# Kernel tuning notes

Measured on AMD Instinct MI355X. Metric: run time of the kernel, lower is better.

Reference implementation:

```python
"""Hybrid decoder layer (Hymba-style parallel head groups) with a macaron FFN pair.

Input  x: (BATCH, SEQ, D_MODEL) float32.
Output y: (BATCH, SEQ, D_MODEL).

N_META learned meta tokens are prepended once before the first layer. Each layer:
  h = h + 1/2 * SwiGLU_1(RMSNorm(h))
  h = h + W_out [ DiffAttn_ALiBi(RMSNorm(h)) ; ForgettingAttn(RMSNorm(h)) ]
  h = h + 1/2 * SwiGLU_2(RMSNorm(h))
then one final RMSNorm; meta-token rows are dropped.
Both attention groups read one combined input projection whose columns are
partitioned into [q_diff | k_diff | v_diff | q_fox | k_fox | v_fox | forget logits].
Both are causal and swept in 128-query blocks; the meta tokens are front-padded
with masked rows so they form their own leading partial block.
"""
import math
import jax, jax.numpy as jnp
from jax import lax
import numpy as np

D_MODEL = 4096
BATCH = 1
SEQ = 8192
DEPTH = 1

N_META = 16
BLOCK = 128
PAD = (-N_META) % BLOCK
HEAD_DIM = 128
DIFF_V_DIM = 2 * HEAD_DIM
DIFF_WIDTH = D_MODEL // 2
FOX_WIDTH = D_MODEL - DIFF_WIDTH
N_DIFF_HEADS = DIFF_WIDTH // DIFF_V_DIM
N_FOX_HEADS = FOX_WIDTH // HEAD_DIM
MIX_WIDTH = DIFF_WIDTH + FOX_WIDTH
D_FF = 256 * ((8 * D_MODEL // 3 + 255) // 256)
SPLIT_SIZES = (DIFF_WIDTH, DIFF_WIDTH, DIFF_WIDTH, FOX_WIDTH, FOX_WIDTH, FOX_WIDTH, N_FOX_HEADS)
IN_COLS = sum(SPLIT_SIZES)
RMS_EPS = 1e-6
SUBLN_EPS = 1e-5
NEG_INF = -1e30


def rms_norm(x, g, eps=RMS_EPS):
    xf = x.astype(jnp.float32)
    y = xf * lax.rsqrt(jnp.mean(xf * xf, axis=-1, keepdims=True) + eps)
    return (y * g.astype(jnp.float32)).astype(x.dtype)


def swiglu(h, w_gate, w_up, w_down):
    return (jax.nn.silu(h @ w_gate) * (h @ w_up)) @ w_down


def alibi_slopes(n):
    return 2.0 ** (-8.0 * jnp.arange(1, n + 1, dtype=jnp.float32) / n)


def hybrid_mixer(h, w_in, b_forget, lambda_q1, lambda_k1, lambda_q2, lambda_k2,
                 subln_gain, w_out, lambda_init):
    B, L, _ = h.shape
    proj = h @ w_in
    proj = jnp.pad(proj, ((0, 0), (PAD, 0), (0, 0)))
    Lp = L + PAD
    n_blocks = Lp // BLOCK
    q_d, k_d, v_d, q_f, k_f, v_f, f_logit = jnp.split(
        proj, np.cumsum(SPLIT_SIZES)[:-1].tolist(), axis=-1)
    q_d = q_d.reshape(B, Lp, N_DIFF_HEADS, 2, HEAD_DIM)
    k_d = k_d.reshape(B, Lp, N_DIFF_HEADS, 2, HEAD_DIM)
    v_d = v_d.reshape(B, Lp, N_DIFF_HEADS, DIFF_V_DIM)
    q_f = q_f.reshape(B, Lp, N_FOX_HEADS, HEAD_DIM)
    k_f = k_f.reshape(B, Lp, N_FOX_HEADS, HEAD_DIM)
    v_f = v_f.reshape(B, Lp, N_FOX_HEADS, HEAD_DIM)

    pos = jnp.arange(Lp)
    key_valid = pos >= PAD
    scale = HEAD_DIM ** -0.5

    log_f = jax.nn.log_sigmoid(f_logit.astype(jnp.float32) + b_forget.astype(jnp.float32))
    log_f = jnp.where(key_valid[None, :, None], log_f, 0.0)
    cum = jnp.swapaxes(jnp.cumsum(log_f, axis=1), 1, 2)

    lam = (jnp.exp(jnp.sum(lambda_q1.astype(jnp.float32) * lambda_k1.astype(jnp.float32)))
           - jnp.exp(jnp.sum(lambda_q2.astype(jnp.float32) * lambda_k2.astype(jnp.float32)))
           + lambda_init)
    slopes = alibi_slopes(N_DIFF_HEADS)

    def block(i):
        start = i * BLOCK
        qpos = start + jnp.arange(BLOCK)
        rel = (qpos[:, None] - pos[None, :]).astype(jnp.float32)
        mask = (rel >= 0) & key_valid[None, :]
        qd = lax.dynamic_slice_in_dim(q_d, start, BLOCK, axis=1)
        s = jnp.einsum('bqhcd,bkhcd->bhcqk', qd, k_d).astype(jnp.float32) * scale
        s = s - slopes[:, None, None, None] * rel
        p = jax.nn.softmax(jnp.where(mask, s, NEG_INF), axis=-1)
        a = (p[:, :, 0] - lam * p[:, :, 1]).astype(v_d.dtype)
        o_d = jnp.einsum('bhqk,bkhe->bqhe', a, v_d)
        qf = lax.dynamic_slice_in_dim(q_f, start, BLOCK, axis=1)
        cq = lax.dynamic_slice_in_dim(cum, start, BLOCK, axis=2)
        s = jnp.einsum('bqhd,bkhd->bhqk', qf, k_f).astype(jnp.float32) * scale
        s = s + cq[..., :, None] - cum[..., None, :]
        p = jax.nn.softmax(jnp.where(mask, s, NEG_INF), axis=-1)
        o_f = jnp.einsum('bhqk,bkhd->bqhd', p.astype(v_f.dtype), v_f)
        return o_d, o_f

    o_d, o_f = lax.map(block, jnp.arange(n_blocks))
    o_d = jnp.moveaxis(o_d, 0, 1).reshape(B, Lp, N_DIFF_HEADS, DIFF_V_DIM)[:, PAD:]
    o_f = jnp.moveaxis(o_f, 0, 1).reshape(B, Lp, N_FOX_HEADS, HEAD_DIM)[:, PAD:]
    o_d = rms_norm(o_d, subln_gain, SUBLN_EPS) * (1.0 - lambda_init)
    o = jnp.concatenate([o_d.reshape(B, L, DIFF_WIDTH), o_f.reshape(B, L, FOX_WIDTH)], axis=-1)
    return o @ w_out


def setup_inputs(seed: int = 0) -> dict:
    key = jax.random.key(seed)
    ks = jax.random.split(key, 20)
    f32 = jnp.float32
    n = lambda k, shape, s: jax.random.normal(k, shape, f32) * s
    gain = lambda k, shape: 1.0 + 0.02 * jax.random.normal(k, shape, f32)
    return {
        'x': jax.random.normal(ks[0], (BATCH, SEQ, D_MODEL), f32),
        'meta_tokens': n(ks[1], (N_META, D_MODEL), 1.0),
        'ffn1_norm': gain(ks[2], (DEPTH, D_MODEL)),
        'ffn1_w_gate': n(ks[3], (DEPTH, D_MODEL, D_FF), D_MODEL ** -0.5),
        'ffn1_w_up': n(ks[4], (DEPTH, D_MODEL, D_FF), D_MODEL ** -0.5),
        'ffn1_w_down': n(ks[5], (DEPTH, D_FF, D_MODEL), D_FF ** -0.5),
        'mix_norm': gain(ks[6], (DEPTH, D_MODEL)),
        'w_in': n(ks[7], (DEPTH, D_MODEL, IN_COLS), D_MODEL ** -0.5),
        'b_forget': n(ks[8], (DEPTH, N_FOX_HEADS), 0.5) + 1.0,
        'lambda_q1': n(ks[9], (DEPTH, HEAD_DIM), 0.1),
        'lambda_k1': n(ks[10], (DEPTH, HEAD_DIM), 0.1),
        'lambda_q2': n(ks[11], (DEPTH, HEAD_DIM), 0.1),
        'lambda_k2': n(ks[12], (DEPTH, HEAD_DIM), 0.1),
        'subln_gain': gain(ks[13], (DEPTH, DIFF_V_DIM)),
        'w_out': n(ks[14], (DEPTH, MIX_WIDTH, D_MODEL), MIX_WIDTH ** -0.5),
        'ffn2_norm': gain(ks[15], (DEPTH, D_MODEL)),
        'ffn2_w_gate': n(ks[16], (DEPTH, D_MODEL, D_FF), D_MODEL ** -0.5),
        'ffn2_w_up': n(ks[17], (DEPTH, D_MODEL, D_FF), D_MODEL ** -0.5),
        'ffn2_w_down': n(ks[18], (DEPTH, D_FF, D_MODEL), D_FF ** -0.5),
        'final_norm': gain(ks[19], (D_MODEL,)),
    }


def reference(x, meta_tokens, ffn1_norm, ffn1_w_gate, ffn1_w_up, ffn1_w_down,
              mix_norm, w_in, b_forget, lambda_q1, lambda_k1, lambda_q2, lambda_k2,
              subln_gain, w_out, ffn2_norm, ffn2_w_gate, ffn2_w_up, ffn2_w_down,
              final_norm):
    B = x.shape[0]
    meta = jnp.broadcast_to(meta_tokens[None].astype(x.dtype), (B, N_META, D_MODEL))
    h = jnp.concatenate([meta, x], axis=1)
    for l in range(DEPTH):
        lambda_init = 0.8 - 0.6 * math.exp(-0.3 * l)
        h = h + 0.5 * swiglu(rms_norm(h, ffn1_norm[l]), ffn1_w_gate[l], ffn1_w_up[l], ffn1_w_down[l])
        h = h + hybrid_mixer(rms_norm(h, mix_norm[l]), w_in[l], b_forget[l],
                             lambda_q1[l], lambda_k1[l], lambda_q2[l], lambda_k2[l],
                             subln_gain[l], w_out[l], lambda_init)
        h = h + 0.5 * swiglu(rms_norm(h, ffn2_norm[l]), ffn2_w_gate[l], ffn2_w_up[l], ffn2_w_down[l])
    return rms_norm(h, final_norm)[:, N_META:]
```

## Files before the change

kernel.hip:

```cpp
#include <hip/hip_runtime.h>
#include <cstdio>
#include <cstdint>
#ifndef MK_N_LAUNCHES
#define MK_N_LAUNCHES 1
#endif
namespace pg8 {
#define PG8_LAS __attribute__((address_space(3)))
typedef unsigned short bf16_t;
typedef short bf16x8 __attribute__((ext_vector_type(8)));
typedef float f32x4 __attribute__((ext_vector_type(4)));
typedef unsigned u32x4 __attribute__((ext_vector_type(4)));
constexpr int BM = 256, BK = 64, HALF = 128, HTB = HALF * BK * 2  , STAGE_BYTES = 8 * HTB, NXCD = 8, WGM = 8;

__host__ __device__ __forceinline__ int lds_byte(int r, int c) { const int st = (r >> 4) * 2 + (c >> 5), rr = r & 15, cc = c & 31, ob = rr * 64 + cc * 2; return st * 1024 + (ob ^ (((ob >> 9) & 1) << 5)); }
__host__ __device__ __forceinline__ void stage_rc(int b, int& R, int& C) { const int st = b / 1024, sb = b % 1024, swz = sb ^ (((sb >> 9) & 1) << 5); R = (st >> 1) * 16 + swz / 64; C = (st & 1) * 32 + (swz % 64) / 2; }
__host__ __device__ __forceinline__ int perm32(int rho) { const int n = rho >> 4, i = rho & 15; return 8 * (i >> 2) + 4 * n + (i & 3); }

struct Unit { int pm, pn; };
struct Gemm { const bf16_t* A; const bf16_t* Bt; int M, N, K; };

struct StaticOrder {
    int nM, nN, nwg, G, c;
    __host__ __device__ void init(int M, int N, int G_, int c_) { nM = M / BM; nN = N / BM; nwg = nM * nN; G = G_; c = c_; }
    __host__ __device__ bool next(int i, Unit& u) const {
// ... 354 lines not shown
    if (NT > 1) { VMW(); SWRITE_H(1); }
    __syncthreads();
#define HALF_STEP(PX0, PX1, mnX, alX, PY0, PY1, alY, t, KB, VB, SB) do {                                                      \
        SBAR(); qkt<KB>(PX0, PX1, K_lds, r32, hi, S.qr, bias_l + KBASE(t));                                                   \
        finishSM(PY0, PY1, alY, l_reg, pa0, pa1, pa2, pa3); SBAR();                                                           \
        if ((t) + 1 < NT) { SLOAD_H(Kh, Vh, KBASE((t) + 1)); SBAR(); }                                                        \
        pv_tile<VB>(o, vb0, pa0, pa1, pa2, pa3); MASKT(PX0, PX1, (t)); partialSM(PX0, PX1, m_reg, mnX, alX);                  \
        __syncthreads();                                                                                                      \
        if ((t) + 1 < NT) { VMW(); SWRITE_H(SB); }                                                                            \
        RESC(alX); __syncthreads(); } while (0)
    for (int t = 1; t + 1 < NT; t += 2) {
        HALF_STEP(pB0, pB1, mnB, alB, pA0, pA1, alA, t, 1, 0, 0);
        HALF_STEP(pA0, pA1, mnA, alA, pB0, pB1, alB, t + 1, 0, 1, 1);
    }
    const bool even = (NT & 1) == 0;
    if (even) { SBAR(); qkt<1>(pB0, pB1, K_lds, r32, hi, S.qr, bias_l + KBASE(NT - 1)); SBAR(); }
    SLOAD_H(nxt.K, nxt.V, kbn); SBAR();
    int tz = threadIdx.x; asm volatile("" : "+v"(tz));
    const int r32b = tz & 31, hib = (tz >> 5) & 1;
    { const bf16* qn = nxt.Q + (unsigned)((wid * QBLK + r32b) * D + hib * 8);
#pragma unroll
    for (int d0 = 0; d0 < 8; ++d0) S.qr[d0] = load8(qn + d0 * 16); }
    SBAR();
    finishSM(pA0, pA1, alA, l_reg, pa0, pa1, pa2, pa3); SBAR();
    pv_tile<0>(o, vb0, pa0, pa1, pa2, pa3);
    if (even) { MASKT(pB0, pB1, NT - 1); partialSM(pB0, pB1, m_reg, mnB, alB); __syncthreads(); RESC(alB);
        finishSM(pB0, pB1, alB, l_reg, pa0, pa1, pa2, pa3); SBAR(); pv_tile<1>(o, vb0, pa0, pa1, pa2, pa3); }
    SBAR(); SEAM_K0();
    if (hi == 0) li_l[r32] = l_reg; asm volatile("s_waitcnt lgkmcnt(0)" ::: "memory");
    float rli[16];
#pragma unroll
    for (int r = 0; r < 16; ++r) rli[r] = __builtin_amdgcn_rcpf(li_l[crow(r, hi)]);
    bf16* Ow = cur.O + (size_t)(wid * QBLK) * OP + (unsigned)(4 * hib * OP + r32b);
#pragma unroll
    for (int r = 0; r < 16; ++r) { const int orow0 = (r & 3) + 8 * (r >> 2);
#pragma unroll
        for (int d0 = 0; d0 < 4; ++d0) { const float v = o[d0][r] * rli[r];
            const float vn = __shfl_xor(v, 1);
            if ((r32b & 1) == 0) *(unsigned*)(Ow + orow0 * OP + d0 * 32) = cvtpk(v, vn); } }
    __syncthreads();
#undef RESC
#undef KBASE
#undef MASKT
#undef SEAM_K0
#undef HALF_STEP
}
#undef ROW
#undef VMW
#undef VMWN
#undef SLOAD_H
#undef SWRITE_HK
#undef SWRITE_HV
#undef SWRITE_H
#undef KSWZ
#undef SBAR
}

constexpr int NWAVES = 8;
constexpr int N_LAUNCHES = MK_N_LAUNCHES;
constexpr int N_PHASES = 13;
constexpr int DM = 4096, SEQ = 8192, NMETA = 16, DFF = 11008, NGU = 2 * DFF, INCOLS = 12304, NQKV = 12288, NIN = 12544, HD = 128;
constexpr int PADF = 240, XR0 = 256, MP = 8448;
constexpr int NCHUNK = 96;
constexpr float RMS_EPS = 1e-6f, SUBLN_EPS = 1e-5f, LAMBDA_INIT = 0.2f;
constexpr float INV_SCALE = 11.313708498984761f;

constexpr size_t MiB = 1u << 20;
constexpr size_t WS_CTL = 0, CTL_ZERO_BYTES = 1 * MiB;
constexpr size_t SZ_WGU = (size_t)NGU * DM * 2, SZ_WD = (size_t)DM * DFF * 2, SZ_WIN = (size_t)NIN * DM * 2, SZ_WOUT = (size_t)DM * DM * 2;
constexpr size_t WS_W1GU = 1 * MiB, WS_W1D = WS_W1GU + SZ_WGU, WS_WIN = WS_W1D + SZ_WD, WS_WOUT = WS_WIN + SZ_WIN, WS_W2GU = WS_WOUT + SZ_WOUT, WS_W2D = WS_W2GU + SZ_WGU;
constexpr size_t WS_H = WS_W2D + SZ_WD;
constexpr size_t WS_XN = WS_H + (size_t)MP * DM * 4;
constexpr size_t WS_BIG = WS_XN + (size_t)MP * DM * 2;
constexpr size_t SZ_BIG = (size_t)NCHUNK * MP * HD * 2;
constexpr size_t WS_O = WS_BIG + SZ_BIG;
constexpr size_t WS_O1 = WS_O + (size_t)MP * DM * 2;
constexpr size_t WS_LOGIT = WS_O1 + (size_t)MP * DM * 2;
constexpr size_t WS_BIAS = WS_LOGIT + (size_t)MP * 16 * 4;
constexpr size_t WS_END = WS_BIAS + (size_t)24 * MP * 4;
static_assert((size_t)MP * DFF * 2 <= SZ_BIG, "FFN hidden fits the shared region");
static_assert(WS_W1GU % 256 == 0 && WS_W1D % 256 == 0 && WS_WIN % 256 == 0 && WS_H % 256 == 0 && WS_XN % 256 == 0 && WS_BIG % 256 == 0 && WS_O % 256 == 0 && WS_LOGIT % 256 == 0 && WS_BIAS % 256 == 0, "alignment");
constexpr int CW_BAR = 4096;
constexpr int CW_QUEUE = 8192;
constexpr int CW_T1Q = 9216, CW_CONVQ = 9280;
constexpr int CW_NORM = 12288;

constexpr int RING_OFF = 0, RING_BYTES = 135168;
constexpr int LDSCTL_OFF = RING_BYTES, MISC_OFF = LDSCTL_OFF + 320;
constexpr int LDS_BYTES = 147456;
static_assert(MISC_OFF + 128 <= LDS_BYTES && att::ATT_LDS_BYTES <= RING_BYTES, "LDS map");

#define GAS __attribute__((address_space(1)))
#define LAS __attribute__((address_space(3)))
typedef unsigned short bf16;
typedef unsigned v4u __attribute__((ext_vector_type(4)));
typedef unsigned v2u __attribute__((ext_vector_type(2)));
typedef float f32x4 __attribute__((ext_vector_type(4)));
typedef GAS unsigned gu32;
#define RLX_AGENT __ATOMIC_RELAXED, __HIP_MEMORY_SCOPE_AGENT
#define LDS_WAIT() asm volatile("s_waitcnt lgkmcnt(0)" ::: "memory")
#define VM_WAIT() asm volatile("s_waitcnt vmcnt(0)" ::: "memory")
__device__ __forceinline__ unsigned f2bf(float f) { unsigned u = __builtin_bit_cast(unsigned, f); return (u + 0x7fffu + ((u >> 16) & 1u)) >> 16; }
__device__ __forceinline__ unsigned pk2(float lo, float hi) { return f2bf(lo) | (f2bf(hi) << 16); }
__device__ __forceinline__ float bf_lo(unsigned w) { return __builtin_bit_cast(float, w << 16); }
__device__ __forceinline__ float bf_hi(unsigned w) { return __builtin_bit_cast(float, w & 0xffff0000u); }
#define XB_TMO      128
#define XB_XCNT(j)  (256  + 64 * (j))
#define XB_XSUB(j)  (1280 + 64 * (j))
#define XB_XGEN(j)  (2304 + 64 * (j))
#define XB_TOP      3328
#define XB_TOPGEN   3392
#define XCD_BAR_WORDS 3456
#define XB_SPIN_CAP (1u << 18)

__device__ __forceinline__ unsigned xb_ld(unsigned* p)              { return __hip_atomic_load(p, __ATOMIC_RELAXED, __HIP_MEMORY_SCOPE_AGENT); }
__device__ __forceinline__ unsigned xb_add(unsigned* p, unsigned v) { return __hip_atomic_fetch_add(p, v, __ATOMIC_RELAXED, __HIP_MEMORY_SCOPE_AGENT); }
__device__ __forceinline__ unsigned xb_xcc_id() { return (unsigned)__builtin_amdgcn_s_getreg((3 << 11) | 20) & 0xFu; }
#define XB_SPIN(cond, bar) do { unsigned _sp = 0; while (cond) { __builtin_amdgcn_s_sleep(1); \
    if ((++_sp & 255u) == 0u) { if (xb_ld(&(bar)[XB_TMO])) break; if (_sp > XB_SPIN_CAP) { atomicAdd(&(bar)[XB_TMO], 1u); break; } } } } while (0)

struct XcdBarrier {
    unsigned* bar; unsigned x;
    volatile LAS unsigned* st;
};

__device__ __forceinline__ XcdBarrier xcd_barrier_post(unsigned* bar, volatile LAS unsigned* st) {
    XcdBarrier b; b.bar = bar; b.x = xb_xcc_id(); b.st = st;
    if (threadIdx.x == 0) (void)xb_add(&bar[XB_XCNT(b.x)], 1u);
    return b;
}
__device__ __forceinline__ void xcd_barrier_complete(unsigned* bar, unsigned x, unsigned& nloc, unsigned& nx) {
    const unsigned G = gridDim.x * gridDim.y * gridDim.z;
    unsigned sum, cnt, mine, sp = 0u;
    for (;;) {
        sum = 0u; cnt = 0u; mine = 0u;
#pragma unroll
        for (unsigned j = 0; j < 16; ++j) { const unsigned c = xb_ld(&bar[XB_XCNT(j)]); sum += c; cnt += (c > 0u) ? 1u : 0u; mine = (j == x) ? c : mine; }
        if (sum == G) break;
        __builtin_amdgcn_s_sleep(1);
        if ((++sp & 255u) == 0u) { if (xb_ld(&bar[XB_TMO])) break; if (sp > XB_SPIN_CAP) { atomicAdd(&bar[XB_TMO], 1u); break; } }
    }
    nloc = mine > 0u ? mine : 1u; nx = cnt > 0u ? cnt : 1u;
}

__device__ __forceinline__ void xcd_barrier(const XcdBarrier& b) {
    asm volatile("s_waitcnt vmcnt(0)" ::: "memory");
    __syncthreads();
    if (threadIdx.x == 0) {
        unsigned* bar = b.bar;
        __builtin_amdgcn_s_waitcnt(0);
        unsigned nloc = b.st[0], nx = b.st[1];
        if (nloc == 0u) { xcd_barrier_complete(bar, b.x, nloc, nx); b.st[0] = nloc; b.st[1] = nx; }
        const unsigned old = xb_add(&bar[XB_XSUB(b.x)], 1u);
        const unsigned gen = old / nloc;
        if (old + 1u == (gen + 1u) * nloc) {
            __builtin_amdgcn_fence(__ATOMIC_RELEASE, "agent");
            asm volatile("s_waitcnt vmcnt(0)" ::: "memory");
            const unsigned og = xb_add(&bar[XB_TOP], 1u);
            const unsigned tg = og / nx;
            if (og + 1u == (tg + 1u) * nx) xb_add(&bar[XB_TOPGEN], 1u);
            else XB_SPIN(xb_ld(&bar[XB_TOPGEN]) == tg, bar);
            __builtin_amdgcn_fence(__ATOMIC_ACQUIRE, "agent");
            xb_add(&bar[XB_XGEN(b.x)], 1u);
            asm volatile("s_waitcnt vmcnt(0)" ::: "memory");
        } else {
            XB_SPIN(xb_ld(&bar[XB_XGEN(b.x)]) == gen, bar);
            __builtin_amdgcn_fence(__ATOMIC_ACQUIRE, "agent");
// ... 79 lines not shown
}


typedef short bf16x8_t __attribute__((ext_vector_type(8)));
__device__ __forceinline__ f32x4 thin16(const bf16* a, const bf16* b, int nsteps) {
    f32x4 acc = {0.f, 0.f, 0.f, 0.f};
    int s = 0;
    for (; s + 16 <= nsteps; s += 16) {
        bf16x8_t av[16], bv[16];
#pragma unroll
        for (int u = 0; u < 16; ++u) { av[u] = *(const GAS bf16x8_t*)(a + (s + u) * 32); bv[u] = *(const GAS bf16x8_t*)(b + (s + u) * 32); }
#pragma unroll
        for (int u = 0; u < 16; ++u) acc = __builtin_amdgcn_mfma_f32_16x16x32_bf16(av[u], bv[u], acc, 0, 0, 0);
    }
    if (s < nsteps) {
        bf16x8_t av[15], bv[15];
#pragma unroll
        for (int u = 0; u < 15; ++u) if (s + u < nsteps) { av[u] = *(const GAS bf16x8_t*)(a + (s + u) * 32); bv[u] = *(const GAS bf16x8_t*)(b + (s + u) * 32); }
#pragma unroll
        for (int u = 0; u < 15; ++u) if (s + u < nsteps) acc = __builtin_amdgcn_mfma_f32_16x16x32_bf16(av[u], bv[u], acc, 0, 0, 0);
    }
    return acc;
}
__device__ __forceinline__ void thin16x2(const bf16* a, const bf16* b0, const bf16* b1, int nsteps, f32x4& acc0, f32x4& acc1) {
    acc0 = (f32x4){0.f, 0.f, 0.f, 0.f}; acc1 = (f32x4){0.f, 0.f, 0.f, 0.f};
    for (int s = 0; s + 8 <= nsteps; s += 8) {
        bf16x8_t av[8], bv[8], cv[8];
#pragma unroll
        for (int u = 0; u < 8; ++u) { av[u] = *(const GAS bf16x8_t*)(a + (s + u) * 32); bv[u] = *(const GAS bf16x8_t*)(b0 + (s + u) * 32); cv[u] = *(const GAS bf16x8_t*)(b1 + (s + u) * 32); }
#pragma unroll
        for (int u = 0; u < 8; ++u) { acc0 = __builtin_amdgcn_mfma_f32_16x16x32_bf16(av[u], bv[u], acc0, 0, 0, 0); acc1 = __builtin_amdgcn_mfma_f32_16x16x32_bf16(av[u], cv[u], acc1, 0, 0, 0); }
    }
}
__device__ __forceinline__ float thin_reduce(LAS float* red, f32x4 acc, int tid, int lane, int wave) {
    *(LAS f32x4*)(red + wave * 256 + lane * 4) = acc;
    __syncthreads();
    float s = 0.f;
    if (tid < 256) {
#pragma unroll
        for (int w = 0; w < 8; ++w) s += red[w * 256 + tid];
    }
    __syncthreads();
    return s;
}
__device__ __forceinline__ int hidden_tid() { int t = threadIdx.x; asm volatile("" : "+v"(t)); return t; }
struct Args { const float* in[20]; float* out; unsigned char* ws; int ph_lo, ph_hi; };

__global__ void __launch_bounds__(NWAVES * 64, 2) hymba_fwd(Args args) {
    extern __shared__ __attribute__((aligned(16))) unsigned char lds[];
    Frame F;
    F.lds = (LAS unsigned char*)lds;
    F.MISC = (volatile LAS unsigned*)(F.lds + MISC_OFF);
    F.tid = threadIdx.x; F.lane = F.tid & 63; F.wave = __builtin_amdgcn_readfirstlane(F.tid >> 6);
    F.G = gridDim.x; { const int bx = blockIdx.x; F.vcu = (F.G % 8 == 0) ? (bx % 8) * (F.G / 8) + bx / 8 : bx; }
    unsigned char* ws = args.ws;
    F.ctl = (gu32*)(ws + WS_CTL);
    const float* x = args.in[0]; const float* meta = args.in[1];
    bf16* W1GU = (bf16*)(ws + WS_W1GU); bf16* W1D = (bf16*)(ws + WS_W1D); bf16* WIN = (bf16*)(ws + WS_WIN); bf16* WOUT = (bf16*)(ws + WS_WOUT);
    bf16* W2GU = (bf16*)(ws + WS_W2GU); bf16* W2D = (bf16*)(ws + WS_W2D);
    float* H = (float*)(ws + WS_H); bf16* XN = (bf16*)(ws + WS_XN); bf16* ACT = (bf16*)(ws + WS_BIG); bf16* PROJ = (bf16*)(ws + WS_BIG);
    bf16* OB = (bf16*)(ws + WS_O); bf16* O1B = (bf16*)(ws + WS_O1); float* LOGIT = (float*)(ws + WS_LOGIT); float* BIAS = (float*)(ws + WS_BIAS);
    unsigned long long* SS0 = (unsigned long long*)(ws + WS_CTL + 256 * 1024); unsigned long long* SS1 = (unsigned long long*)(ws + WS_CTL + 384 * 1024); unsigned long long* SS2 = (unsigned long long*)(ws + WS_CTL + 512 * 1024);
    for (int u = F.tid; u < (LDS_BYTES - LDSCTL_OFF) / 4; u += NWAVES * 64) ((LAS unsigned*)(F.lds + LDSCTL_OFF))[u] = 0u;
    __syncthreads();
    XcdBarrier bar; bar.bar = (unsigned*)(F.ctl + CW_BAR); bar.x = 0; bar.st = nullptr;
    if (N_LAUNCHES == 1) bar = xcd_barrier_post((unsigned*)(F.ctl + CW_BAR), F.MISC + 8);
#define GRID_BAR() do { if (N_LAUNCHES == 1) xcd_barrier(bar); } while (0)
    const int lo = args.ph_lo, hi = args.ph_hi;
#define IN(k) (lo <= (k) && (k) < hi)
#define BOTH(k) (IN(k) && IN((k) + 1))
    const int gw = F.vcu * NWAVES + F.wave, NGW = F.G * NWAVES;

    constexpr int I_GU = (DM / 64) * (DFF / 64), I_D = (DFF / 64) * (DM / 64), I_IN = (DM / 64) * 193, I_OUT = (DM / 64) * (DM / 64);
    constexpr int NITEMS = 4 * I_GU + 2 * I_D + I_IN + I_OUT, N0 = 2 * I_GU;
#define T_DECODE(T_, it_) do { int r_ = (it_);                                                                                     \
            if (r_ < I_GU) { T_ = t_item(args.in[3], DFF, DM, DFF / 64, DFF, W1GU, 256, 0, r_, args.in[2]); break; } r_ -= I_GU;                 \
            if (r_ < I_GU) { T_ = t_item(args.in[4], DFF, DM, DFF / 64, DFF, W1GU, 256, 128, r_, args.in[2]); break; } r_ -= I_GU;               \
            if (r_ < I_D) { T_ = t_item(args.in[5], DM, DFF, DM / 64, DM, W1D, 128, 0, r_, nullptr); break; } r_ -= I_D;                      \
            if (r_ < I_IN) { T_ = t_item(args.in[7], INCOLS, DM, 193, INCOLS, WIN, 128, 0, r_, args.in[6]); break; } r_ -= I_IN;                 \
            if (r_ < I_OUT) { T_ = t_item(args.in[14], DM, DM, DM / 64, DM, WOUT, 128, 0, r_, nullptr); break; } r_ -= I_OUT;                 \
            if (r_ < I_GU) { T_ = t_item(args.in[16], DFF, DM, DFF / 64, DFF, W2GU, 256, 0, r_, args.in[15]); break; } r_ -= I_GU;                \
            if (r_ < I_GU) { T_ = t_item(args.in[17], DFF, DM, DFF / 64, DFF, W2GU, 256, 128, r_, args.in[15]); break; } r_ -= I_GU;              \
            T_ = t_item(args.in[18], DM, DFF, DM / 64, DM, W2D, 128, 0, r_, nullptr); } while (0)
    if (IN(0)) {
        const int tid = hidden_tid(), lane = tid & 63; (void)tid; (void)lane;
        LAS float* scr = (LAS float*)(F.lds + RING_OFF + F.wave * 16640);
        {
            f32x4 va[16], vb[16]; TItem ta, tb;
            int it = gw;
            if (it < N0) {
                T_DECODE(ta, it); t_load(va, ta, lane);
                for (;;) {
                    const int itn = it + NGW;
                    if (itn < N0) { T_DECODE(tb, itn); t_load(vb, tb, lane); }
                    t_store(va, ta, scr, lane);
                    if (itn >= N0) break;
                    const int it2 = itn + NGW;
                    if (it2 < N0) { T_DECODE(ta, it2); t_load(va, ta, lane); }
                    t_store(vb, tb, scr, lane);
                    if (it2 >= N0) break;
                    it = it2;
                }
            }
        }
        { GAS v4u* z = (GAS v4u*)(WIN + (size_t)12352 * DM); const size_t n16 = (size_t)(NIN - 12352) * DM * 2 / 16;
          for (size_t i = (size_t)blockIdx.x * 512 + tid; i < n16; i += (size_t)F.G * 512) z[i] = (v4u){0u, 0u, 0u, 0u}; }
        for (int m = PADF + gw; m < MP; m += NGW)
            raw_row_bf16(m < XR0 ? meta + (size_t)(m - PADF) * DM : x + (size_t)(m - XR0) * DM, XN + (size_t)m * DM, SS0 + m, lane);
        if (BOTH(0)) GRID_BAR();
    }
    if (IN(1)) {
        constexpr int GG = 224;
        const int tid = hidden_tid(), lane = tid & 63;
        volatile LAS int* MQ = (volatile LAS int*)(F.lds + MISC_OFF) + 16;
        if ((int)blockIdx.x < GG) {
            pg8::Gemm g{XN + (size_t)XR0 * DM, W1GU, SEQ, NGU, DM}; pg8::StaticOrder S; S.init(SEQ, NGU, GG, (int)blockIdx.x);
            pg8::EpiSwiGLU E{ACT, DFF, XR0, SS0};
            pg8::gemm_phase<pg8::EpiSwiGLU, pg8::StaticOrder, true, true>(F.lds + RING_OFF, g, S, E);
        }
        {
            LAS float* red = (LAS float*)(F.lds + RING_OFF);
            const bf16* a = XN + (size_t)(PADF + (lane & 15)) * DM + 512 * F.wave + 8 * (lane >> 4);
            for (;;) {
                if (tid == 0) MQ[4] = (int)__hip_atomic_fetch_add((unsigned*)(F.ctl + CW_T1Q), 4u, RLX_AGENT);
                __syncthreads();
                const int cb0 = MQ[4];
                if (cb0 >= DFF / 16) break;
                f32x4 ag[4], au[4];
#pragma unroll
                for (int i = 0; i < 4; ++i) { const int c0 = 16 * (cb0 + i); const bf16* b0 = W1GU + (size_t)((c0 >> 7) * 256 + (c0 & 127) + (lane & 15)) * DM + 512 * F.wave + 8 * (lane >> 4);
                    thin16x2(a, b0, b0 + (size_t)128 * DM, 16, ag[i], au[i]); }
#pragma unroll
                for (int i = 0; i < 4; ++i) { *(LAS f32x4*)(red + ((2 * i) * 8 + F.wave) * 256 + lane * 4) = ag[i]; *(LAS f32x4*)(red + ((2 * i + 1) * 8 + F.wave) * 256 + lane * 4) = au[i]; }
                __syncthreads();
                if (tid < 256) { const int l = tid >> 2, tok = 4 * (l >> 4) + (tid & 3), col = l & 15; const float rs = pg8::rstd_of(SS0, PADF + tok, RMS_EPS);
#pragma unroll
                    for (int i = 0; i < 4; ++i) { float gs = 0.f, us = 0.f;
#pragma unroll
                        for (int w = 0; w < 8; ++w) { gs += red[((2 * i) * 8 + w) * 256 + tid]; us += red[((2 * i + 1) * 8 + w) * 256 + tid]; }
                        ACT[(size_t)(PADF + tok) * DFF + 16 * (cb0 + i) + col] = (bf16)f2bf(pg8::silu_mul(gs * rs, us * rs)); } }
                __syncthreads();
            }
            __syncthreads();
        }
        {
            LAS float* scr = (LAS float*)(F.lds + RING_OFF + F.wave * 16640);
            constexpr int NQ = NITEMS - N0, CHK = 8;
            int q_it = 0, q_end = 0, q_next = 0;
#define Q_POP(dst_) do { int v_ = 0; if (lane == 0) v_ = (int)__hip_atomic_fetch_add((unsigned*)(F.ctl + CW_CONVQ), (unsigned)CHK, RLX_AGENT); dst_ = __builtin_amdgcn_readfirstlane(v_); } while (0)
#define Q_NEXT(dst_) do { if (q_it >= q_end) { if (q_next < NQ) { q_it = q_next; q_end = (q_next + CHK) < NQ ? (q_next + CHK) : NQ; Q_POP(q_next); } } \
                          if (q_it < q_end) { dst_ = q_it; ++q_it; } else dst_ = -1; } while (0)
            Q_POP(q_next);
            f32x4 va[16], vb[16], vc[16]; TItem ta, tb, tc; int i0, i1, i2;
            Q_NEXT(i0); if (i0 >= 0) { T_DECODE(ta, N0 + i0); t_load(va, ta, lane); }
            Q_NEXT(i1); if (i1 >= 0) { T_DECODE(tb, N0 + i1); t_load(vb, tb, lane); }
            for (;;) {
                if (i0 < 0) break;
                Q_NEXT(i2); if (i2 >= 0) { T_DECODE(tc, N0 + i2); t_load(vc, tc, lane); }
                t_store(va, ta, scr, lane);
                if (i1 < 0) break;
                Q_NEXT(i0); if (i0 >= 0) { T_DECODE(ta, N0 + i0); t_load(va, ta, lane); }
                t_store(vb, tb, scr, lane);
                if (i2 < 0) break;
                Q_NEXT(i1); if (i1 >= 0) { T_DECODE(tb, N0 + i1); t_load(vb, tb, lane); }
                t_store(vc, tc, scr, lane);
            }
#undef Q_POP
#undef Q_NEXT
        }
        if (BOTH(1)) GRID_BAR();
    }
    if (IN(2)) {
        pg8::Gemm g{ACT + (size_t)XR0 * DFF, W1D, SEQ, DM, DFF}; pg8::StaticOrder S; S.init(SEQ, DM, F.G, (int)blockIdx.x);
        pg8::EpiResid<true> E{x, XR0, H, DM, 0.5f, XR0, XN, SS1};
        pg8::gemm_phase<pg8::EpiResid<true>, pg8::StaticOrder, true, true>(F.lds + RING_OFF, g, S, E);
        {
            const int tid = hidden_tid(), lane = tid & 63;
            LAS float* red = (LAS float*)(F.lds + RING_OFF);
            const bf16* a = ACT + (size_t)(PADF + (lane & 15)) * DFF + 1376 * F.wave + 8 * (lane >> 4);
            for (int cb = blockIdx.x; cb < DM / 16; cb += F.G) {
                const int c0 = 16 * cb; const bf16* b = W1D + (size_t)(c0 + (lane & 15)) * DFF + 1376 * F.wave + 8 * (lane >> 4);
                const float sum = thin_reduce(red, thin16(a, b, 43), tid, lane, F.wave);
                if (tid < 256) { const int l = tid >> 2, tok = 4 * (l >> 4) + (tid & 3), col = l & 15; const float hv = meta[(size_t)tok * DM + c0 + col] + 0.5f * sum;
                    H[(size_t)(PADF + tok) * DM + c0 + col] = hv; XN[(size_t)(PADF + tok) * DM + c0 + col] = (bf16)f2bf(hv);
                    float sq = hv * hv; sq += __shfl_xor(sq, 4); sq += __shfl_xor(sq, 8); sq += __shfl_xor(sq, 16); sq += __shfl_xor(sq, 32);
                    if (col == 0) __hip_atomic_fetch_add(SS1 + PADF + tok, (unsigned long long)(sq * 16777216.0f), RLX_AGENT); }
            }
        }
        if (BOTH(2)) GRID_BAR();
    }
    if (IN(4)) {
        pg8::Gemm g{XN + (size_t)XR0 * DM, WIN, SEQ, NQKV, DM}; pg8::StaticOrder S; S.init(SEQ, NQKV, F.G, (int)blockIdx.x);
        pg8::EpiProj E{PROJ, (size_t)MP * HD, LOGIT, XR0, SS1};
        pg8::gemm_phase<pg8::EpiProj, pg8::StaticOrder, true, true>(F.lds + RING_OFF, g, S, E);
        {
            const int tid = hidden_tid(), lane = tid & 63;
            LAS float* red = (LAS float*)(F.lds + RING_OFF);
            const size_t CH = (size_t)MP * HD;
            constexpr int NTASK = 513 + SEQ / 16;
            f32x4 accs[5];
#pragma unroll
            for (int i = 0; i < 5; ++i) { const int t = (int)blockIdx.x + i * F.G; accs[i] = (f32x4){0.f, 0.f, 0.f, 0.f};
                if (t < NTASK) { int arow, brow; if (t < 512) { const int kc = t >> 3, chunk = kc < 32 ? 16 + kc : 32 + kc; arow = PADF; brow = chunk * 128 + (t & 7) * 16; }
                    else if (t == 512) { arow = PADF; brow = NQKV; } else { arow = XR0 + 16 * (t - 513); brow = NQKV; }
                    accs[i] = thin16(XN + (size_t)(arow + (lane & 15)) * DM + 512 * F.wave + 8 * (lane >> 4), WIN + (size_t)(brow + (lane & 15)) * DM + 512 * F.wave + 8 * (lane >> 4), 16); } }
#pragma unroll
            for (int i = 0; i < 5; ++i) *(LAS f32x4*)(red + (i * 8 + F.wave) * 256 + lane * 4) = accs[i];
            __syncthreads();
            if (tid < 256) {
#pragma unroll
                for (int i = 0; i < 5; ++i) { const int t = (int)blockIdx.x + i * F.G;
                    if (t < NTASK) { float sum = 0.f;
#pragma unroll
                        for (int w = 0; w < 8; ++w) sum += red[(i * 8 + w) * 256 + tid];
                        int arow, brow; if (t < 512) { const int kc = t >> 3, chunk = kc < 32 ? 16 + kc : 32 + kc; arow = PADF; brow = chunk * 128 + (t & 7) * 16; }
                        else if (t == 512) { arow = PADF; brow = NQKV; } else { arow = XR0 + 16 * (t - 513); brow = NQKV; }
                        const int l = tid >> 2, tok = 4 * (l >> 4) + (tid & 3), col = l & 15;
                        sum *= pg8::rstd_of(SS1, arow + tok, RMS_EPS);
                        if (t < 512) PROJ[(size_t)(brow >> 7) * CH + (size_t)(arow + tok) * HD + (brow & 127) + col] = (bf16)f2bf(sum);
                        else LOGIT[(size_t)(arow + tok) * 16 + col] = sum; } }
            }
            __syncthreads();
            for (int i = blockIdx.x * 512 + tid; i < 64 * 48 * 16; i += F.G * 512) { const int kc = i / (48 * 16), r = i - kc * (48 * 16), chunk = kc < 32 ? 16 + kc : 32 + kc;
                *(GAS v4u*)(PROJ + (size_t)chunk * CH + (size_t)192 * HD + r * 8) = (v4u){0u, 0u, 0u, 0u}; }
        }
        if (BOTH(4)) GRID_BAR();
    }
    if (IN(5)) {
        const int tid = hidden_tid(), lane = tid & 63; (void)tid; (void)lane;
        const int b = blockIdx.x;
        const float NEGINF = -__builtin_inff();
        if (b < 16) {
            LAS double* ds = (LAS double*)(F.lds + RING_OFF);
            const float bf = args.in[8][b];
            float val[17]; double loc = 0.0;
            const int r0 = PADF + 17 * tid;
#pragma unroll
            for (int i = 0; i < 17; ++i) { const int r = r0 + i; float v = 0.f;
                if (r < MP) { const float xl = LOGIT[(size_t)r * 16 + b] + bf; v = fminf(xl, 0.f) - log1pf(expf(-fabsf(xl))); }
                val[i] = v; loc += (double)v; }
            ds[tid] = loc; __syncthreads();
#pragma unroll 1
            for (int o = 1; o < 512; o <<= 1) { double t = 0.0; if (tid >= o) t = ds[tid - o]; __syncthreads(); ds[tid] += t; __syncthreads(); }
            double run = tid > 0 ? ds[tid - 1] : 0.0;
            float* dst = BIAS + (size_t)(8 + b) * MP;
#pragma unroll
            for (int i = 0; i < 17; ++i) { const int r = r0 + i; run += (double)val[i]; if (r < MP) dst[r] = (float)(-run * (double)INV_SCALE); }
            for (int r = tid; r < PADF; r += 512) dst[r] = NEGINF;
            __syncthreads();
        } else if (b < 24) {
            const int h = b - 16; const float slope = exp2f(-(float)(h + 1));
            float* dst = BIAS + (size_t)h * MP;
// ... 27 lines not shown
#define QLEN(q_) ((4 + ((q_) < 4 ? 1 : 3)) * 32)
#define ATT_POP(dst_) do { int code_ = -1;                                                                                                 \
            for (int k_ = 0; k_ < 8; ++k_) { const int q_ = (home + k_) & 7;                                                               \
                const unsigned idx_ = __hip_atomic_fetch_add((unsigned*)(F.ctl + CW_QUEUE + 64 * q_), 1u, RLX_AGENT);                      \
                if (idx_ < (unsigned)QLEN(q_)) { code_ = q_ * 256 + (int)idx_; break; } }                                                  \
            dst_ = code_; } while (0)
#define ATT_REF(R_, code_) do { const int q_ = (code_) >> 8, i_ = (code_) & 255; int vh_, qb_;                                              \
            if (i_ < 128) { const int ii_ = i_ & 63, h_ = (i_ < 64) ? 4 + (q_ >> 1) : 3 - (q_ >> 1); vh_ = 4 * h_ + 2 * (q_ & 1) + (ii_ & 1); qb_ = 32 - (ii_ >> 1); } \
            else { const int ii_ = i_ - 128, nf_ = q_ < 4 ? 1 : 3, f_ = ii_ % nf_; qb_ = 32 - ii_ / nf_; vh_ = 32 + (q_ < 4 ? q_ : 4 + 3 * (q_ - 4) + f_); }  \
            int qc_, kc_, vc_, bi_; att::bf16* ob_;                                                                                         \
            if (vh_ < 32) { const int h_ = vh_ >> 2, c_ = (vh_ >> 1) & 1, hf_ = vh_ & 1; qc_ = 2 * h_ + c_; kc_ = 16 + 2 * h_ + c_; vc_ = 32 + 2 * h_ + hf_; bi_ = h_; \
                            ob_ = (c_ ? O1B : OB) + h_ * 256 + hf_ * 128; }                                                                \
            else { const int h_ = vh_ - 32; qc_ = 48 + h_; kc_ = 64 + h_; vc_ = 80 + h_; bi_ = 8 + h_; ob_ = OB + 2048 + h_ * 128; }        \
            R_.Q = PROJ + (size_t)qc_ * CH + (size_t)qb_ * 256 * HD; R_.K = PROJ + (size_t)kc_ * CH; R_.V = PROJ + (size_t)vc_ * CH;        \
            R_.O = ob_ + (size_t)qb_ * 256 * DM; R_.P0 = qb_ * 256;                                                                         \
            const float* bt_ = BIAS + (size_t)bi_ * MP;                                                                                     \
            const float qn_ = __builtin_bit_cast(float, __hip_atomic_load((unsigned*)(F.ctl + CW_NORM + qc_), RLX_AGENT));                   \
            const float kn_ = __builtin_bit_cast(float, __hip_atomic_load((unsigned*)(F.ctl + CW_NORM + kc_), RLX_AGENT));                   \
            const float c0_ = 2.0f * sqrtf(qn_ * kn_) * 1.002f - bt_[R_.P0];                                                               \
            const int ln_ = hidden_tid() & 63, j1_ = 3 + ln_, j2_ = 67 + ln_, je_ = 4 * qb_;                                                                       \
            const bool ns1_ = j1_ < je_ ? !((c0_ + bt_[64 * j1_ + 63]) * (att::SCALE * 1.4426950408889634f) < -160.0f) : true;              \
            const bool ns2_ = j2_ < je_ ? !((c0_ + bt_[64 * j2_ + 63]) * (att::SCALE * 1.4426950408889634f) < -160.0f) : true;              \
            const unsigned long long m1_ = __ballot(ns1_), m2_ = __ballot(ns2_);                                                            \
            int jl_ = m1_ ? 3 + __builtin_ctzll(m1_) : (m2_ ? 67 + __builtin_ctzll(m2_) : je_); if (jl_ > je_) jl_ = je_;                  \
            R_.jlo = __builtin_amdgcn_readfirstlane(jl_); R_##_bias = bt_; } while (0)
#define ATT_BIAS(R_) do { for (int i_ = 16 * R_.jlo + tid; i_ < (R_.P0 + 256) / 4; i_ += 512) *(f32x4*)(al + att::BIAS_OFF + 16 * i_) = *(const f32x4*)(R_##_bias + 4 * i_); } while (0)
        if (tid == 0) { int c0, c1; ATT_POP(c0); if (c0 >= 0) ATT_POP(c1); else c1 = -1; MQ[0] = c0; MQ[2] = c1; }
        __syncthreads();
        const int c_first = MQ[0]; int c_nxt = MQ[2];
        if (c_first >= 0) {
            att::Seam S; att::BlockRef cur, nxt; const float* cur_bias; const float* nxt_bias;
            ATT_REF(cur, c_first);
            ATT_BIAS(cur);
            att::attn_prime(cur, al, S);
            for (;;) {
                const bool last = c_nxt < 0;
                if (!last) ATT_REF(nxt, c_nxt); else { nxt = cur; nxt_bias = cur_bias; }
                if (tid == 0) { int c2 = -1; if (!last) ATT_POP(c2); MQ[0] = c2; }
                att::attn_block(cur, nxt, al, S);
                if (last) break;
                cur = nxt; cur_bias = nxt_bias; c_nxt = MQ[0];
                ATT_BIAS(cur); __syncthreads();
            }
        }
#undef QLEN
#undef ATT_POP
#undef ATT_REF
#undef ATT_BIAS
        if (BOTH(6)) GRID_BAR();
    }
    if (IN(7)) {
        const int tid = hidden_tid(), lane = tid & 63; (void)tid; (void)lane;
        float lam;
        { const float* q1 = args.in[9]; const float* k1 = args.in[10]; const float* q2 = args.in[11]; const float* k2 = args.in[12];
          const float s1 = wave_sum(q1[lane] * k1[lane] + q1[lane + 64] * k1[lane + 64]);
          const float s2 = wave_sum(q2[lane] * k2[lane] + q2[lane + 64] * k2[lane + 64]);
          lam = expf(s1) - expf(s2) + LAMBDA_INIT; }
        const f32x4 gn = *(const f32x4*)(args.in[13] + 4 * lane);
        for (int m = XR0 + gw; m < MP; m += NGW) {
            GAS v2u* o0 = (GAS v2u*)(OB + (size_t)m * DM) + lane; const GAS v2u* o1 = (const GAS v2u*)(O1B + (size_t)m * DM) + lane;
            v2u a[8], c[8];
#pragma unroll
            for (int h = 0; h < 8; ++h) { a[h] = o0[64 * h]; c[h] = o1[64 * h]; }
#pragma unroll
            for (int h = 0; h < 8; ++h) {
                const float x0 = bf_lo(a[h].x) - lam * bf_lo(c[h].x), x1 = bf_hi(a[h].x) - lam * bf_hi(c[h].x), x2 = bf_lo(a[h].y) - lam * bf_lo(c[h].y), x3 = bf_hi(a[h].y) - lam * bf_hi(c[h].y);
                const float ss = wave_sum((x0 * x0 + x1 * x1) + (x2 * x2 + x3 * x3));
                const float r = 1.0f / sqrtf(ss * (1.0f / 256.0f) + SUBLN_EPS);
                v2u w; w.x = pk2(x0 * r * gn.x * (1.0f - LAMBDA_INIT), x1 * r * gn.y * (1.0f - LAMBDA_INIT)); w.y = pk2(x2 * r * gn.z * (1.0f - LAMBDA_INIT), x3 * r * gn.w * (1.0f - LAMBDA_INIT));
                o0[64 * h] = w; }
        }
        if (BOTH(7)) GRID_BAR();
    }
    if (IN(8)) {
        pg8::Gemm g{OB + (size_t)XR0 * DM, WOUT, SEQ, DM, DM}; pg8::StaticOrder S; S.init(SEQ, DM, F.G, (int)blockIdx.x);
        pg8::EpiResid<true> E{H, 0, H, DM, 1.0f, XR0, XN, SS2};
        pg8::gemm_phase<pg8::EpiResid<true>, pg8::StaticOrder, true, true>(F.lds + RING_OFF, g, S, E);
        if (BOTH(8)) GRID_BAR();
    }
    if (IN(10)) {
        pg8::Gemm g{XN + (size_t)XR0 * DM, W2GU, SEQ, NGU, DM}; pg8::StaticOrder S; S.init(SEQ, NGU, F.G, (int)blockIdx.x);
        pg8::EpiSwiGLU E{ACT, DFF, XR0, SS2};
        pg8::gemm_phase<pg8::EpiSwiGLU, pg8::StaticOrder, true, true>(F.lds + RING_OFF, g, S, E);
        if (BOTH(10)) GRID_BAR();
    }
    if (IN(11)) {
        pg8::Gemm g{ACT + (size_t)XR0 * DFF, W2D, SEQ, DM, DFF}; pg8::StaticOrder S; S.init(SEQ, DM, F.G, (int)blockIdx.x);
        pg8::EpiResid<false> E{H, 0, H, DM, 0.5f, XR0, nullptr, nullptr};
        pg8::gemm_phase<pg8::EpiResid<false>, pg8::StaticOrder, true, true>(F.lds + RING_OFF, g, S, E);
        if (BOTH(11)) GRID_BAR();
    }
    if (IN(12)) {
        const int tid = hidden_tid(), lane = tid & 63; (void)tid;
        const GAS f32x4* gr = (const GAS f32x4*)args.in[19] + lane;
        f32x4 gg[16];
#pragma unroll
        for (int j = 0; j < 16; ++j) gg[j] = gr[64 * j];
#define P12_LOAD(V_, m_) do { const GAS f32x4* xr_ = (const GAS f32x4*)(H + (size_t)(m_) * DM) + lane; _Pragma("unroll") for (int j = 0; j < 16; ++j) V_[j] = __builtin_nontemporal_load(xr_ + 64 * j); } while (0)
#define P12_STORE(V_, m_) do { float s_ = 0.f; _Pragma("unroll") for (int j = 0; j < 16; ++j) s_ += (V_[j].x * V_[j].x + V_[j].y * V_[j].y) + (V_[j].z * V_[j].z + V_[j].w * V_[j].w);   \
            const float r_ = 1.0f / sqrtf(wave_sum(s_) * (1.0f / DM) + RMS_EPS); GAS f32x4* o_ = (GAS f32x4*)(args.out + (size_t)((m_) - XR0) * DM) + lane;                      \
            _Pragma("unroll") for (int j = 0; j < 16; ++j) { f32x4 w_; w_.x = V_[j].x * r_ * gg[j].x; w_.y = V_[j].y * r_ * gg[j].y; w_.z = V_[j].z * r_ * gg[j].z; w_.w = V_[j].w * r_ * gg[j].w; \
                __builtin_nontemporal_store(w_, o_ + 64 * j); } } while (0)
        f32x4 va[16], vb[16];
        int m = XR0 + gw;
        if (m < MP) {
            P12_LOAD(va, m);
            for (;;) {
                const int mn = m + NGW;
                if (mn < MP) P12_LOAD(vb, mn);
                P12_STORE(va, m);
                if (mn >= MP) break;
                const int m2 = mn + NGW;
                if (m2 < MP) P12_LOAD(va, m2);
                P12_STORE(vb, mn);
                if (m2 >= MP) break;
                m = m2;
            }
        }
#undef P12_LOAD
#undef P12_STORE
    }
#undef IN
#undef BOTH
#undef GRID_BAR
}

extern "C" void kernel_launch(void* const* d_in, const int* in_sizes, int n_in, void* d_out, int out_size, void* d_ws, size_t ws_size, hipStream_t stream) {
    static int grid = 0;
    if (grid == 0) {
        if (n_in != 20 || in_sizes[0] != SEQ * DM || out_size != SEQ * DM || ws_size < WS_END) { fprintf(stderr, "kernel_launch: shape / workspace mismatch: n_in %d in0 %d out %d ws %zu (need %zu)\n", n_in, n_in > 0 ? in_sizes[0] : -1, out_size, ws_size, (size_t)WS_END); grid = -1; return; }
        int dev = 0, cus = 0, per_cu = 0;
        if (hipGetDevice(&dev) != hipSuccess || hipDeviceGetAttribute(&cus, hipDeviceAttributeMultiprocessorCount, dev) != hipSuccess) { grid = -1; return; }
        if (hipFuncSetAttribute((const void*)hymba_fwd, hipFuncAttributeMaxDynamicSharedMemorySize, LDS_BYTES) != hipSuccess) { fprintf(stderr, "kernel_launch: hipFuncSetAttribute failed\n"); grid = -1; return; }
        if (hipOccupancyMaxActiveBlocksPerMultiprocessor(&per_cu, (const void*)hymba_fwd, NWAVES * 64, LDS_BYTES) != hipSuccess || per_cu < 1) { fprintf(stderr, "kernel_launch: occupancy query reports %d\n", per_cu); }
        (void)hipGetLastError();
        grid = cus;
        if (grid * 5 < 513 + SEQ / 16 || grid % 8 != 0) { fprintf(stderr, "kernel_launch: built for a 256-CU device (grid %d)\n", grid); grid = -1; return; }
    }
    if (grid < 0) return;
    if (hipMemsetAsync((char*)d_ws + WS_CTL, 0, CTL_ZERO_BYTES, stream) != hipSuccess) return;
    Args a{};
    for (int i = 0; i < 20; ++i) a.in[i] = (const float*)d_in[i];
    a.out = (float*)d_out; a.ws = (unsigned char*)d_ws;
#if defined(PROBE_PHASE)
    a.ph_lo = 0; a.ph_hi = PROBE_PHASE + 1; hipLaunchKernelGGL(hymba_fwd, dim3(grid), dim3(NWAVES * 64), LDS_BYTES, stream, a);
    if (hipMemsetAsync((char*)d_ws + WS_CTL + CW_BAR * 4, 0, (CW_QUEUE + 8 * 64 - CW_BAR) * 4, stream) != hipSuccess) return;
    a.ph_lo = PROBE_PHASE; a.ph_hi = N_PHASES; hipLaunchKernelGGL(hymba_fwd, dim3(grid), dim3(NWAVES * 64), LDS_BYTES, stream, a);
#else
    if (N_LAUNCHES == 1) { a.ph_lo = 0; a.ph_hi = N_PHASES; hipLaunchKernelGGL(hymba_fwd, dim3(grid), dim3(NWAVES * 64), LDS_BYTES, stream, a); }
    else for (int p = 0; p < N_PHASES; ++p) { a.ph_lo = p; a.ph_hi = p + 1; hipLaunchKernelGGL(hymba_fwd, dim3(grid), dim3(NWAVES * 64), LDS_BYTES, stream, a); }
#endif
}
```

Measured before the change: 5.611 ms.

## Defer FFN2 down-proj weight conversion to overlap with FFN2 gate/up GEMM

Weight conversion (transpose/cast to bf16) for the second FFN's down projection moves out of phase 1 and runs after the phase-10 gate/up GEMM, using a second atomic work queue. Phase 1 then has less conversion work to finish before its barrier. The number of blocks given to the phase-1 SwiGLU GEMM also rises from 224 to 232. The risk is that phase 10 gets longer, and that the new queue counter must be zeroed along with the existing ones.

```diff
diff --git a/kernel.hip b/kernel.hip
--- a/kernel.hip
+++ b/kernel.hip
@@ -460,7 +460,7 @@
 static_assert(WS_W1GU % 256 == 0 && WS_W1D % 256 == 0 && WS_WIN % 256 == 0 && WS_H % 256 == 0 && WS_XN % 256 == 0 && WS_BIG % 256 == 0 && WS_O % 256 == 0 && WS_LOGIT % 256 == 0 && WS_BIAS % 256 == 0, "alignment");
 constexpr int CW_BAR = 4096;
 constexpr int CW_QUEUE = 8192;
-constexpr int CW_T1Q = 9216, CW_CONVQ = 9280;
+constexpr int CW_T1Q = 9216, CW_CONVQ = 9280, CW_CONVQ2 = 9344;
 constexpr int CW_NORM = 12288;
 
 constexpr int RING_OFF = 0, RING_BYTES = 135168;
@@ -706,6 +706,31 @@
             if (r_ < I_GU) { T_ = t_item(args.in[16], DFF, DM, DFF / 64, DFF, W2GU, 256, 0, r_, args.in[15]); break; } r_ -= I_GU;                \
             if (r_ < I_GU) { T_ = t_item(args.in[17], DFF, DM, DFF / 64, DFF, W2GU, 256, 128, r_, args.in[15]); break; } r_ -= I_GU;              \
             T_ = t_item(args.in[18], DM, DFF, DM / 64, DM, W2D, 128, 0, r_, nullptr); } while (0)
+#define Q_POP(dst_, QW_) do { int v_ = 0; if (lane == 0) v_ = (int)__hip_atomic_fetch_add((unsigned*)(F.ctl + (QW_)), 8u, RLX_AGENT); dst_ = __builtin_amdgcn_readfirstlane(v_); } while (0)
+#define Q_NEXT(dst_, QW_) do { if (q_it >= q_end) { if (q_next < NQ) { q_it = q_next; q_end = (q_next + CHK) < NQ ? (q_next + CHK) : NQ; Q_POP(q_next, QW_); } } \
+                          if (q_it < q_end) { dst_ = q_it; ++q_it; } else dst_ = -1; } while (0)
+#define CONV_STREAM(QW_, FIRST_, COUNT_) do { \
+        { \
+            LAS float* scr = (LAS float*)(F.lds + RING_OFF + F.wave * 16640); \
+            const int NQ = (COUNT_); constexpr int CHK = 8; \
+            int q_it = 0, q_end = 0, q_next = 0; \
+            Q_POP(q_next, QW_); \
+            f32x4 va[16], vb[16], vc[16]; TItem ta, tb, tc; int i0, i1, i2; \
+            Q_NEXT(i0, QW_); if (i0 >= 0) { T_DECODE(ta, (FIRST_) + i0); t_load(va, ta, lane); } \
+            Q_NEXT(i1, QW_); if (i1 >= 0) { T_DECODE(tb, (FIRST_) + i1); t_load(vb, tb, lane); } \
+            for (;;) { \
+                if (i0 < 0) break; \
+                Q_NEXT(i2, QW_); if (i2 >= 0) { T_DECODE(tc, (FIRST_) + i2); t_load(vc, tc, lane); } \
+                t_store(va, ta, scr, lane); \
+                if (i1 < 0) break; \
+                Q_NEXT(i0, QW_); if (i0 >= 0) { T_DECODE(ta, (FIRST_) + i0); t_load(va, ta, lane); } \
+                t_store(vb, tb, scr, lane); \
+                if (i2 < 0) break; \
+                Q_NEXT(i1, QW_); if (i1 >= 0) { T_DECODE(tb, (FIRST_) + i1); t_load(vb, tb, lane); } \
+                t_store(vc, tc, scr, lane); \
+            } \
+        } \
+    } while (0)
     if (IN(0)) {
         const int tid = hidden_tid(), lane = tid & 63; (void)tid; (void)lane;
         LAS float* scr = (LAS float*)(F.lds + RING_OFF + F.wave * 16640);
@@ -734,7 +759,7 @@
         if (BOTH(0)) GRID_BAR();
     }
     if (IN(1)) {
-        constexpr int GG = 224;
+        constexpr int GG = 232;
         const int tid = hidden_tid(), lane = tid & 63;
         volatile LAS int* MQ = (volatile LAS int*)(F.lds + MISC_OFF) + 16;
         if ((int)blockIdx.x < GG) {
@@ -767,31 +792,7 @@
             }
             __syncthreads();
         }
-        {
-            LAS float* scr = (LAS float*)(F.lds + RING_OFF + F.wave * 16640);
-            constexpr int NQ = NITEMS - N0, CHK = 8;
-            int q_it = 0, q_end = 0, q_next = 0;
-#define Q_POP(dst_) do { int v_ = 0; if (lane == 0) v_ = (int)__hip_atomic_fetch_add((unsigned*)(F.ctl + CW_CONVQ), (unsigned)CHK, RLX_AGENT); dst_ = __builtin_amdgcn_readfirstlane(v_); } while (0)
-#define Q_NEXT(dst_) do { if (q_it >= q_end) { if (q_next < NQ) { q_it = q_next; q_end = (q_next + CHK) < NQ ? (q_next + CHK) : NQ; Q_POP(q_next); } } \
-                          if (q_it < q_end) { dst_ = q_it; ++q_it; } else dst_ = -1; } while (0)
-            Q_POP(q_next);
-            f32x4 va[16], vb[16], vc[16]; TItem ta, tb, tc; int i0, i1, i2;
-            Q_NEXT(i0); if (i0 >= 0) { T_DECODE(ta, N0 + i0); t_load(va, ta, lane); }
-            Q_NEXT(i1); if (i1 >= 0) { T_DECODE(tb, N0 + i1); t_load(vb, tb, lane); }
-            for (;;) {
-                if (i0 < 0) break;
-                Q_NEXT(i2); if (i2 >= 0) { T_DECODE(tc, N0 + i2); t_load(vc, tc, lane); }
-                t_store(va, ta, scr, lane);
-                if (i1 < 0) break;
-                Q_NEXT(i0); if (i0 >= 0) { T_DECODE(ta, N0 + i0); t_load(va, ta, lane); }
-                t_store(vb, tb, scr, lane);
-                if (i2 < 0) break;
-                Q_NEXT(i1); if (i1 >= 0) { T_DECODE(tb, N0 + i1); t_load(vb, tb, lane); }
-                t_store(vc, tc, scr, lane);
-            }
-#undef Q_POP
-#undef Q_NEXT
-        }
+        CONV_STREAM(CW_CONVQ, N0, NITEMS - N0 - I_D);
         if (BOTH(1)) GRID_BAR();
     }
     if (IN(2)) {
@@ -985,6 +986,8 @@
         pg8::Gemm g{XN + (size_t)XR0 * DM, W2GU, SEQ, NGU, DM}; pg8::StaticOrder S; S.init(SEQ, NGU, F.G, (int)blockIdx.x);
         pg8::EpiSwiGLU E{ACT, DFF, XR0, SS2};
         pg8::gemm_phase<pg8::EpiSwiGLU, pg8::StaticOrder, true, true>(F.lds + RING_OFF, g, S, E);
+        { const int tid = hidden_tid(), lane = tid & 63; (void)tid;
+          CONV_STREAM(CW_CONVQ2, NITEMS - I_D, I_D); }
         if (BOTH(10)) GRID_BAR();
     }
     if (IN(11)) {
```

Measured after the change: 5.581 ms, median of 2. No clear change (-0.5%).
